# Kernel optimization log

Hardware: AMD Instinct MI355X
Metric: run time of the kernel (lower is better)

## Reference

```python
"""Hybrid bidirectional encoder layer (post-LN with DeepNorm residual scaling).

Per layer:
  h   = x @ w_in                       one combined input projection, columns split into
                                       [pool channels 512 | q latent 384 | kv latent 256 | rope key 32]
  A   = multi-scale centred pooling mixer on the 512 pool channels (4 groups of 128,
        windows 2/4/8/16, mean minus self, per-group linear map, per-channel scale)
  B   = multi-head latent attention (8 heads, low-rank q and kv, decoupled shared rotary key),
        bidirectional, swept over 128-query blocks
  x   = LayerNorm(alpha * x + concat(A, B) @ w_o)
  x   = LayerNorm(alpha * x + SwiGLU(x))
Inputs: x (BATCH, SEQ, D_MODEL) float32, positions (BATCH, SEQ) int32, per-layer weights stacked on a
leading DEPTH axis. Output: (BATCH, SEQ, D_MODEL).
"""
import math
import jax, jax.numpy as jnp
from jax import lax

D_MODEL = 1024
BATCH = 4
SEQ = 4096
DEPTH = 1

MIX_WIDTH = D_MODEL
POOL_WIDTH = D_MODEL // 2
POOL_WINDOWS = (2, 4, 8, 16)
POOL_GROUPS = len(POOL_WINDOWS)
POOL_GROUP_DIM = POOL_WIDTH // POOL_GROUPS

N_HEADS = 8
QK_NOPE_DIM = 64
QK_ROPE_DIM = 32
V_HEAD_DIM = 64
QK_HEAD_DIM = QK_NOPE_DIM + QK_ROPE_DIM
ATTN_WIDTH = N_HEADS * V_HEAD_DIM
Q_LORA_RANK = 384
KV_LORA_RANK = 256
ROPE_THETA = 10000.0
Q_BLOCK = 128

IN_WIDTH = POOL_WIDTH + Q_LORA_RANK + KV_LORA_RANK + QK_ROPE_DIM

FFN_HIDDEN = int(math.ceil(8 * D_MODEL / 3 / 256) * 256)

DEEPNORM_ALPHA = (2.0 * DEPTH) ** 0.25
DEEPNORM_BETA = (8.0 * DEPTH) ** -0.25
LN_EPS = 1e-5
RMS_EPS = 1e-6


def layer_norm(x, g, b):
    xf = x.astype(jnp.float32)
    mu = jnp.mean(xf, axis=-1, keepdims=True)
    var = jnp.mean(jnp.square(xf - mu), axis=-1, keepdims=True)
    y = (xf - mu) * lax.rsqrt(var + LN_EPS) * g.astype(jnp.float32) + b.astype(jnp.float32)
    return y.astype(x.dtype)


def rms_norm(x, g):
    xf = x.astype(jnp.float32)
    y = xf * lax.rsqrt(jnp.mean(jnp.square(xf), axis=-1, keepdims=True) + RMS_EPS)
    return (y * g.astype(jnp.float32)).astype(x.dtype)


def rope_tables(positions):
    inv_freq = 1.0 / (ROPE_THETA ** (jnp.arange(0, QK_ROPE_DIM, 2, dtype=jnp.float32) / QK_ROPE_DIM))
    ang = positions.astype(jnp.float32)[..., None] * inv_freq
    return jnp.cos(ang)[:, :, None, :], jnp.sin(ang)[:, :, None, :]


def apply_rope(t, cos, sin):
    tf = t.astype(jnp.float32)
    t1, t2 = jnp.split(tf, 2, axis=-1)
    out = jnp.concatenate([t1 * cos - t2 * sin, t2 * cos + t1 * sin], axis=-1)
    return out.astype(t.dtype)


def centred_mean_minus_self(u, window):
    s = u.shape[1]
    uf = u.astype(jnp.float32)
    cs = jnp.concatenate([jnp.zeros_like(uf[:, :1]), jnp.cumsum(uf, axis=1)], axis=1)
    idx = jnp.arange(s)
    lo = jnp.clip(idx - window // 2, 0, s)
    hi = jnp.clip(idx + window - window // 2, 0, s)
    win_sum = jnp.take(cs, hi, axis=1) - jnp.take(cs, lo, axis=1)
    count = (hi - lo).astype(jnp.float32)[None, :, None]
    return (win_sum / count - uf).astype(u.dtype)


def pool_mixer(u, pool_w, pool_scale):
    outs = []
    for g, w in enumerate(POOL_WINDOWS):
        ug = u[..., g * POOL_GROUP_DIM:(g + 1) * POOL_GROUP_DIM]
        pg = centred_mean_minus_self(ug, w)
        outs.append(jnp.einsum('bsc,cd->bsd', pg, pool_w[g]))
    return jnp.concatenate(outs, axis=-1) * pool_scale


def mla_mixer(cq, ckv, kr, cos, sin, q_norm_g, w_q_up, kv_norm_g, w_k_up, w_v_up):
    b, s, _ = cq.shape
    cq = rms_norm(cq, q_norm_g)
    q = jnp.einsum('bsr,re->bse', cq, w_q_up).reshape(b, s, N_HEADS, QK_HEAD_DIM)
    q = jnp.concatenate([q[..., :QK_NOPE_DIM], apply_rope(q[..., QK_NOPE_DIM:], cos, sin)], axis=-1)
    ckv = rms_norm(ckv, kv_norm_g)
    k_nope = jnp.einsum('bsr,re->bse', ckv, w_k_up).reshape(b, s, N_HEADS, QK_NOPE_DIM)
    v = jnp.einsum('bsr,re->bse', ckv, w_v_up).reshape(b, s, N_HEADS, V_HEAD_DIM)
    k_rope = apply_rope(kr[:, :, None, :], cos, sin)
    k = jnp.concatenate([k_nope, jnp.broadcast_to(k_rope, (b, s, N_HEADS, QK_ROPE_DIM))], axis=-1)
    scale = QK_HEAD_DIM ** -0.5
    n_blocks = s // Q_BLOCK
    q_blocks = q.reshape(b, n_blocks, Q_BLOCK, N_HEADS, QK_HEAD_DIM).transpose(1, 0, 2, 3, 4)

    def attend(qb):
        scores = jnp.einsum('bqhd,bkhd->bhqk', qb, k).astype(jnp.float32) * scale
        p = jax.nn.softmax(scores, axis=-1).astype(v.dtype)
        return jnp.einsum('bhqk,bkhd->bqhd', p, v)

    out = lax.map(attend, q_blocks)
    return out.transpose(1, 0, 2, 3, 4).reshape(b, s, ATTN_WIDTH)


def setup_inputs(seed: int = 0) -> dict:
    key = jax.random.key(seed)
    ks = jax.random.split(key, 20)
    L = DEPTH

    def w(k, shape, fan_in, gain=1.0):
        return jax.random.normal(k, shape, jnp.float32) * (fan_in ** -0.5) * gain

    x = jax.random.normal(ks[0], (BATCH, SEQ, D_MODEL), jnp.float32)
    positions = jnp.broadcast_to(jnp.arange(SEQ, dtype=jnp.int32)[None, :], (BATCH, SEQ))
    return {
        "x": x,
        "positions": positions,
        "w_in": w(ks[1], (L, D_MODEL, IN_WIDTH), D_MODEL),
        "pool_w": w(ks[2], (L, POOL_GROUPS, POOL_GROUP_DIM, POOL_GROUP_DIM), POOL_GROUP_DIM, DEEPNORM_BETA),
        "pool_scale": 1.0 + 0.01 * jax.random.normal(ks[3], (L, POOL_WIDTH), jnp.float32),
        "q_norm_g": 1.0 + 0.01 * jax.random.normal(ks[4], (L, Q_LORA_RANK), jnp.float32),
        "w_q_up": w(ks[5], (L, Q_LORA_RANK, N_HEADS * QK_HEAD_DIM), Q_LORA_RANK),
        "kv_norm_g": 1.0 + 0.01 * jax.random.normal(ks[6], (L, KV_LORA_RANK), jnp.float32),
        "w_k_up": w(ks[7], (L, KV_LORA_RANK, N_HEADS * QK_NOPE_DIM), KV_LORA_RANK),
        "w_v_up": w(ks[8], (L, KV_LORA_RANK, N_HEADS * V_HEAD_DIM), KV_LORA_RANK, DEEPNORM_BETA),
        "w_o": w(ks[9], (L, MIX_WIDTH, D_MODEL), MIX_WIDTH, DEEPNORM_BETA),
        "ln1_g": 1.0 + 0.01 * jax.random.normal(ks[10], (L, D_MODEL), jnp.float32),
        "ln1_b": 0.01 * jax.random.normal(ks[11], (L, D_MODEL), jnp.float32),
        "w_gate": w(ks[12], (L, D_MODEL, FFN_HIDDEN), D_MODEL, DEEPNORM_BETA),
        "w_up": w(ks[13], (L, D_MODEL, FFN_HIDDEN), D_MODEL, DEEPNORM_BETA),
        "w_down": w(ks[14], (L, FFN_HIDDEN, D_MODEL), FFN_HIDDEN, DEEPNORM_BETA),
        "ln2_g": 1.0 + 0.01 * jax.random.normal(ks[15], (L, D_MODEL), jnp.float32),
        "ln2_b": 0.01 * jax.random.normal(ks[16], (L, D_MODEL), jnp.float32),
    }


def reference(x, positions, w_in, pool_w, pool_scale, q_norm_g, w_q_up, kv_norm_g, w_k_up, w_v_up,
              w_o, ln1_g, ln1_b, w_gate, w_up, w_down, ln2_g, ln2_b):
    cos, sin = rope_tables(positions)
    o_q = POOL_WIDTH
    o_kv = o_q + Q_LORA_RANK
    o_kr = o_kv + KV_LORA_RANK
    for l in range(DEPTH):
        h = jnp.einsum('bsd,de->bse', x, w_in[l])
        pool_out = pool_mixer(h[..., :o_q], pool_w[l], pool_scale[l])
        attn_out = mla_mixer(h[..., o_q:o_kv], h[..., o_kv:o_kr], h[..., o_kr:], cos, sin,
                             q_norm_g[l], w_q_up[l], kv_norm_g[l], w_k_up[l], w_v_up[l])
        mix = jnp.einsum('bse,ed->bsd', jnp.concatenate([pool_out, attn_out], axis=-1), w_o[l])
        x = layer_norm(DEEPNORM_ALPHA * x + mix, ln1_g[l], ln1_b[l])
        gate = jnp.einsum('bsd,df->bsf', x, w_gate[l])
        up = jnp.einsum('bsd,df->bsf', x, w_up[l])
        ffn = jnp.einsum('bsf,fd->bsd', jax.nn.silu(gate) * up, w_down[l])
        x = layer_norm(DEEPNORM_ALPHA * x + ffn, ln2_g[l], ln2_b[l])
    return x
```

## Files before the change

kernel.hip:

```cpp
#include <hip/hip_runtime.h>
#include <hip/hip_cooperative_groups.h>
#include <cstdio>
#include <cstdint>
#include <cmath>
namespace cg = cooperative_groups;
__device__ __forceinline__ int lane_id_v() { int l; asm volatile("v_mbcnt_lo_u32_b32 %0, -1, 0\n\tv_mbcnt_hi_u32_b32 %0, -1, %0" : "=v"(l)); return l; }
namespace pg8 {
#define PG8_LAS __attribute__((address_space(3)))
typedef unsigned short bf16_t;
typedef short bf16x8 __attribute__((ext_vector_type(8)));
typedef float f32x4 __attribute__((ext_vector_type(4)));
typedef unsigned u32x4 __attribute__((ext_vector_type(4)));
constexpr int BM = 256, BK = 64, HALF = 128, HTB = HALF * BK * 2  , STAGE_BYTES = 8 * HTB, NXCD = 8, WGM = 8;

__host__ __device__ __forceinline__ int lds_byte(int r, int c) { const int st = (r >> 4) * 2 + (c >> 5), rr = r & 15, cc = c & 31, ob = rr * 64 + cc * 2; return st * 1024 + (ob ^ (((ob >> 9) & 1) << 5)); }
__host__ __device__ __forceinline__ void stage_rc(int b, int& R, int& C) { const int st = b / 1024, sb = b % 1024, swz = sb ^ (((sb >> 9) & 1) << 5); R = (st >> 1) * 16 + swz / 64; C = (st & 1) * 32 + (swz % 64) / 2; }
__host__ __device__ __forceinline__ int perm32(int rho) { const int n = rho >> 4, i = rho & 15; return 8 * (i >> 2) + 4 * n + (i & 3); }

struct Unit { int pm, pn; };
struct Gemm { const bf16_t* A; const bf16_t* Bt; int M, N, K; };

struct StaticOrder {
    int nM, nN, nwg, G, c;
    __host__ __device__ void init(int M, int N, int G_, int c_) { nM = M / BM; nN = N / BM; nwg = nM * nN; G = G_; c = c_; }
// ... 127 lines not shown
#undef PG8_BAR
#undef PG8_SCHED
}
}

#ifndef MK_PER_PHASE
#define MK_PER_PHASE 0
#endif
constexpr int D = 1024, BATCH = 4, SEQ = 4096, M = BATCH * SEQ;
constexpr int POOLW = 512, QR = 384, KVR = 256, INW = 1184, INWP = 1280;
constexpr int NH = 8, QKD = 96, VD = 64, FF = 2816;
constexpr float ALPHA = 1.189207115002721f, LN_EPS = 1e-5f, RMS_EPS = 1e-6f;
constexpr float SCQ = 0.14724444602590306f;
constexpr size_t MiB = 1u << 20;
constexpr size_t WS_WIN = 1 * MiB, WS_WPOOL = 7 * MiB / 2, WS_WQ = 4 * MiB, WS_WKV = 5 * MiB, WS_WO = 6 * MiB, WS_WGU = 8 * MiB, WS_WD = 19 * MiB;
constexpr size_t WS_XB = 25 * MiB, WS_U = 57 * MiB, WS_CQ = 73 * MiB, WS_CKV = 85 * MiB, WS_KR = 93 * MiB, WS_CS = 94 * MiB, WS_RSTD = 96 * MiB, WS_PG = 97 * MiB;
constexpr size_t WS_CAT = 113 * MiB, WS_Q = 145 * MiB, WS_K = 169 * MiB, WS_VT = 193 * MiB;
constexpr size_t WS_Y1 = 25 * MiB;
constexpr size_t WS_X1B = 209 * MiB;
constexpr size_t WS_HB = 113 * MiB;
constexpr size_t WS_END = 256 * MiB;
static_assert(WS_WD + (size_t)D * FF * 2 <= WS_XB && WS_HB + (size_t)M * FF * 2 <= WS_X1B && WS_X1B + (size_t)M * D * 2 <= WS_END && WS_Y1 + (size_t)M * D * 4 <= WS_KR, "ws map");
constexpr int LDS_BYTES = 147456;
constexpr int NWAVES = 8;

#define LAS __attribute__((address_space(3)))
typedef unsigned short bf16;
typedef unsigned u32x4 __attribute__((ext_vector_type(4)));
typedef unsigned u32x2 __attribute__((ext_vector_type(2)));
typedef float f32x4 __attribute__((ext_vector_type(4)));
typedef float f32x16 __attribute__((ext_vector_type(16)));
typedef short bf16x8 __attribute__((ext_vector_type(8)));

__device__ __forceinline__ unsigned pk2(float lo, float hi) { return pg8::cvt_pk_bf16(lo, hi); }
__device__ __forceinline__ u32x4 pack8(f32x4 a, f32x4 b) { u32x4 w; w.x = pk2(a[0], a[1]); w.y = pk2(a[2], a[3]); w.z = pk2(b[0], b[1]); w.w = pk2(b[2], b[3]); return w; }
__device__ __forceinline__ float bflo(unsigned w) { return __uint_as_float(w << 16); }
__device__ __forceinline__ float bfhi(unsigned w) { return __uint_as_float(w & 0xffff0000u); }
__device__ __forceinline__ float wave_sum(float v) {
#pragma unroll
    for (int o = 1; o < 64; o <<= 1) v += __shfl_xor(v, o);
    return v;
}

#define XB_TMO      128
#define XB_XCNT(j)  (256  + 64 * (j))
#define XB_XSUB(j)  (1280 + 64 * (j))
#define XB_XGEN(j)  (2304 + 64 * (j))
#define XB_TOP      3328
#define XB_TOPGEN   3392
#define XCD_BAR_WORDS 3456
#define XB_SPIN_CAP (1u << 18)

__device__ __forceinline__ unsigned xb_ld(unsigned* p)              { return __hip_atomic_load(p, __ATOMIC_RELAXED, __HIP_MEMORY_SCOPE_AGENT); }
__device__ __forceinline__ unsigned xb_add(unsigned* p, unsigned v) { return __hip_atomic_fetch_add(p, v, __ATOMIC_RELAXED, __HIP_MEMORY_SCOPE_AGENT); }
__device__ __forceinline__ unsigned xb_xcc_id() { return (unsigned)__builtin_amdgcn_s_getreg((3 << 11) | 20) & 0xFu; }
#define XB_SPIN(cond, bar) do { unsigned _sp = 0; while (cond) { __builtin_amdgcn_s_sleep(1); \
    if ((++_sp & 255u) == 0u) { if (xb_ld(&(bar)[XB_TMO])) break; if (_sp > XB_SPIN_CAP) { atomicAdd(&(bar)[XB_TMO], 1u); break; } } } } while (0)

struct XcdBarrier {
    unsigned* bar; unsigned x;
    volatile LAS unsigned* st;
};

__device__ __forceinline__ XcdBarrier xcd_barrier_post(unsigned* bar, volatile LAS unsigned* st, bool t0) {
    XcdBarrier b; b.bar = bar; b.x = xb_xcc_id(); b.st = st;
    if (t0) (void)xb_add(&bar[XB_XCNT(b.x)], 1u);
// ... 117 lines not shown
    }
};
struct EpiResid {
    static constexpr bool PERM = true, AFTER_DRAIN = false; const float* R; float* Y;
    __device__ __forceinline__ void operator()(const f32x4 (&acc)[2][2][4][2], const Unit& u, int wr_, int wc_, int fr_, int fq_) const {
        const int l_ = lane_id_v(), wr = wr_, wc = wc_, fr = l_ & 15, fq = l_ >> 4; (void)fr_; (void)fq_;
        const int row0 = u.pm * 256 + wr * 64 + fr;
#pragma unroll
        for (int ai = 0; ai < 2; ++ai)
#pragma unroll
            for (int m = 0; m < 4; ++m) { const int row = row0 + ai * 128 + m * 16;
#pragma unroll
                for (int bj = 0; bj < 2; ++bj) { const size_t off = (size_t)row * D + u.pn * 256 + bj * 128 + wc * 32 + 8 * fq;
                    const f32x4 r0 = *(const f32x4*)(R + off), r1 = *(const f32x4*)(R + off + 4);
                    *(f32x4*)(Y + off) = r0 * ALPHA + acc[ai][bj][m][0]; *(f32x4*)(Y + off + 4) = r1 * ALPHA + acc[ai][bj][m][1]; } }
    }
};
__device__ __forceinline__ float silu_mul(float g, float up) { return g * __builtin_amdgcn_rcpf(1.f + __builtin_amdgcn_exp2f(-1.4426950408889634f * g)) * up; }
struct EpiSwiGLU {
    static constexpr bool PERM = true, AFTER_DRAIN = false; bf16* HB;
    __device__ __forceinline__ void operator()(const f32x4 (&acc)[2][2][4][2], const Unit& u, int wr_, int wc_, int fr_, int fq_) const {
        const int l_ = lane_id_v(), wr = wr_, wc = wc_, fr = l_ & 15, fq = l_ >> 4; (void)fr_; (void)fq_;
        const int row0 = u.pm * 256 + wr * 64 + fr, c0 = u.pn * 128 + wc * 32 + 8 * fq;
#pragma unroll
        for (int ai = 0; ai < 2; ++ai)
#pragma unroll
            for (int m = 0; m < 4; ++m) { const int row = row0 + ai * 128 + m * 16; f32x4 h0, h1;
#pragma unroll
                for (int e = 0; e < 4; ++e) { h0[e] = silu_mul(acc[ai][0][m][0][e], acc[ai][1][m][0][e]); h1[e] = silu_mul(acc[ai][0][m][1][e], acc[ai][1][m][1][e]); }
                *(u32x4*)(HB + (size_t)row * FF + c0) = pack8(h0, h1); }
    }
};

template <class SRC> __device__ __forceinline__ void tr_item(SRC src, bf16* WT, int ldt, int k0, int n0, LAS float* scr, int lane) {
#pragma unroll 8
    for (int i = 0; i < 32; ++i) { const int kk = 2 * i + (lane >> 5); scr[kk * 33 + (lane & 31)] = src(k0 + kk, n0 + (lane & 31)); }
    asm volatile("s_waitcnt lgkmcnt(0)" ::: "memory");
    const int c = lane & 7;
#pragma unroll
    for (int j = 0; j < 4; ++j) { const int n = (lane >> 3) + 8 * j; const LAS float* s = scr + (8 * c) * 33 + n;
        u32x4 o; o.x = pk2(s[0 * 33], s[1 * 33]); o.y = pk2(s[2 * 33], s[3 * 33]); o.z = pk2(s[4 * 33], s[5 * 33]); o.w = pk2(s[6 * 33], s[7 * 33]);
        *(u32x4*)(WT + (size_t)(n0 + n) * ldt + k0 + 8 * c) = o; }
    asm volatile("s_waitcnt lgkmcnt(0)" ::: "memory");
}
struct Ptrs {
    const float *x, *w_in, *pool_w, *pool_scale, *qg, *w_q_up, *kvg, *w_k_up, *w_v_up, *w_o, *ln1_g, *ln1_b, *w_gate, *w_up, *w_down, *ln2_g, *ln2_b; const int* pos;
    float* out; unsigned char* ws;
};
#define LAUNDER_TID() const int lane = lane_id_v(), t_l = wave * 64 + lane
__device__ __forceinline__ void p0_prologue(const Ptrs& P, LAS unsigned char* lds, int wave) {
    LAUNDER_TID();
    LAS float* scr = (LAS float*)(lds + wave * 16384);
    const int gw = blockIdx.x * NWAVES + wave, NGW = gridDim.x * NWAVES;
    unsigned char* ws = P.ws;
    bf16 *WinT = (bf16*)(ws + WS_WIN), *WpoolT = (bf16*)(ws + WS_WPOOL), *WqT = (bf16*)(ws + WS_WQ), *WkvT = (bf16*)(ws + WS_WKV), *WoT = (bf16*)(ws + WS_WO), *WguT = (bf16*)(ws + WS_WGU), *WdT = (bf16*)(ws + WS_WD);
    constexpr int I_IN = 16 * 40, I_POOL = 8 * 16, I_Q = 6 * 24, I_KV = 4 * 32, I_O = 16 * 32, I_GU = 16 * 176, I_D = 44 * 32;
    constexpr int NITEMS = I_IN + I_POOL + I_Q + I_KV + I_O + I_GU + I_D;
    for (int it = gw; it < NITEMS; it += NGW) {
        int r = it;
        if (r < I_IN) { const int kb = r / 40, nb = r % 40; const float* W = P.w_in;
            tr_item([=](int k, int n) { return n < INW ? W[(size_t)k * INW + n] : 0.f; }, WinT, D, 64 * kb, 32 * nb, scr, lane); continue; } r -= I_IN;
        if (r < I_POOL) { const int kb = r / 16, nb = r % 16; const float* W = P.pool_w; const float* sc = P.pool_scale; const int gk = kb >> 1, gn = nb >> 2;
            tr_item([=](int k, int n) { return gk == gn ? W[(size_t)gk * 16384 + (k & 127) * 128 + (n & 127)] * sc[n] : 0.f; }, WpoolT, 512, 64 * kb, 32 * nb, scr, lane); continue; } r -= I_POOL;
        if (r < I_Q) { const int kb = r / 24, nb = r % 24; const float* W = P.w_q_up; const float* g = P.qg;
            tr_item([=](int k, int n) { const int h = n / 96, d = n - h * 96; int src = n; if (d >= 64) { const int j = d - 64, i = j >> 1; src = h * 96 + 64 + ((j & 1) ? 16 + i : i); }
                return W[(size_t)k * 768 + src] * g[k]; }, WqT, QR, 64 * kb, 32 * nb, scr, lane); continue; } r -= I_Q;
        if (r < I_KV) { const int kb = r / 32, nb = r % 32; const float* Wk = P.w_k_up; const float* Wv = P.w_v_up; const float* g = P.kvg;
            tr_item([=](int k, int n) { return (n < 512 ? Wk[(size_t)k * 512 + n] : Wv[(size_t)k * 512 + n - 512]) * g[k]; }, WkvT, KVR, 64 * kb, 32 * nb, scr, lane); continue; } r -= I_KV;
        if (r < I_O) { const int kb = r / 32, nb = r % 32; const float* W = P.w_o;
            tr_item([=](int k, int n) { return W[(size_t)k * D + n]; }, WoT, D, 64 * kb, 32 * nb, scr, lane); continue; } r -= I_O;
        if (r < I_GU) { const int kb = r / 176, nb = r % 176; const float* Wg = P.w_gate; const float* Wu = P.w_up;
            tr_item([=](int k, int n) { const int pn = n >> 8, w = n & 255; return w < 128 ? Wg[(size_t)k * FF + pn * 128 + w] : Wu[(size_t)k * FF + pn * 128 + w - 128]; }, WguT, D, 64 * kb, 32 * nb, scr, lane); continue; } r -= I_GU;
        { const int kb = r / 32, nb = r % 32; const float* W = P.w_down;
            tr_item([=](int k, int n) { return W[(size_t)k * D + n]; }, WdT, FF, 64 * kb, 32 * nb, scr, lane); }
    }
    bf16* XB = (bf16*)(ws + WS_XB);
    const int gt = blockIdx.x * 512 + t_l, NT = gridDim.x * 512;
    for (int c = gt; c < M * D / 8; c += NT) { const f32x4 a = *(const f32x4*)(P.x + (size_t)c * 8), b = *(const f32x4*)(P.x + (size_t)c * 8 + 4); *(u32x4*)(XB + (size_t)c * 8) = pack8(a, b); }
}

__device__ __forceinline__ void unpack_add(float (&a)[8], u32x4 w) { a[0] += bflo(w.x); a[1] += bfhi(w.x); a[2] += bflo(w.y); a[3] += bfhi(w.y); a[4] += bflo(w.z); a[5] += bfhi(w.z); a[6] += bflo(w.w); a[7] += bfhi(w.w); }
__device__ __forceinline__ float sumsq8(u32x4 w) { float s = 0.f; float v;
    v = bflo(w.x); s += v * v; v = bfhi(w.x); s += v * v; v = bflo(w.y); s += v * v; v = bfhi(w.y); s += v * v; v = bflo(w.z); s += v * v; v = bfhi(w.z); s += v * v; v = bflo(w.w); s += v * v; v = bfhi(w.w); s += v * v; return s; }
__device__ __forceinline__ void rope_cs(int pos, int i, float& c, float& s) {
    const double f = i == 0 ? 1.0 : i == 1 ? 0.5623413251903491 : i == 2 ? 0.31622776601683794 : i == 3 ? 0.1778279410038923 : i == 4 ? 0.1 : i == 5 ? 0.05623413251903491 : i == 6 ? 0.03162277660168379 : i == 7 ? 0.01778279410038923
                   : i == 8 ? 0.01 : i == 9 ? 0.005623413251903491 : i == 10 ? 0.0031622776601683794 : i == 11 ? 0.0017782794100389228 : i == 12 ? 0.001 : i == 13 ? 0.0005623413251903491 : i == 14 ? 0.00031622776601683794 : 0.00017782794100389227;
    const double t = (double)pos * f * 0.15915494309189535;
    const float rev = (float)(t - rint(t));
    c = __builtin_amdgcn_cosf(rev); s = __builtin_amdgcn_sinf(rev);
}
__device__ __forceinline__ void p2_tokens(const Ptrs& P, int wave) {
    LAUNDER_TID(); (void)t_l;
    unsigned char* ws = P.ws;
    const bf16 *U = (const bf16*)(ws + WS_U), *CQ = (const bf16*)(ws + WS_CQ), *CKV = (const bf16*)(ws + WS_CKV), *KR = (const bf16*)(ws + WS_KR);
    bf16 *PG = (bf16*)(ws + WS_PG), *K = (bf16*)(ws + WS_K); float *CS = (float*)(ws + WS_CS), *RSTD = (float*)(ws + WS_RSTD);
    const int gw = blockIdx.x * NWAVES + wave, NGW = gridDim.x * NWAVES;
    for (int m = gw; m < M; m += NGW) {
        const int s = m & (SEQ - 1), b0 = m - s, b = m >> 12;
        { const int g = lane >> 4, w = 2 << g; int lo = s - (w >> 1); if (lo < 0) lo = 0; int hi = s + w - (w >> 1); if (hi > SEQ) hi = SEQ;
          float a[8] = {0.f, 0.f, 0.f, 0.f, 0.f, 0.f, 0.f, 0.f};
          for (int j = lo; j < hi; ++j) unpack_add(a, *(const u32x4*)(U + (size_t)(b0 + j) * POOLW + lane * 8));
          float sf[8] = {0.f, 0.f, 0.f, 0.f, 0.f, 0.f, 0.f, 0.f}; unpack_add(sf, *(const u32x4*)(U + (size_t)m * POOLW + lane * 8));
          const float inv = 1.f / (float)(hi - lo);
          u32x4 o; o.x = pk2(a[0] * inv - sf[0], a[1] * inv - sf[1]); o.y = pk2(a[2] * inv - sf[2], a[3] * inv - sf[3]); o.z = pk2(a[4] * inv - sf[4], a[5] * inv - sf[5]); o.w = pk2(a[6] * inv - sf[6], a[7] * inv - sf[7]);
          *(u32x4*)(PG + (size_t)m * POOLW + lane * 8) = o; }
        { float sq = 0.f; if (lane < 48) sq = sumsq8(*(const u32x4*)(CQ + (size_t)m * QR + lane * 8));
          float sk = 0.f; if (lane < 32) sk = sumsq8(*(const u32x4*)(CKV + (size_t)m * KVR + lane * 8));
          sq = wave_sum(sq); sk = wave_sum(sk);
          if (lane == 0) { RSTD[m * 2] = 1.f / sqrtf(sq * (1.f / QR) + RMS_EPS); RSTD[m * 2 + 1] = 1.f / sqrtf(sk * (1.f / KVR) + RMS_EPS); } }
        { const int hd = lane >> 3, ii = lane & 7, i0 = 2 * ii, i1 = i0 + 1; const int pos = P.pos[m];
          float c0, s0, c1, s1; rope_cs(pos, i0, c0, s0); rope_cs(pos, i1, c1, s1);
          const unsigned w1 = *(const unsigned*)(KR + (size_t)m * 32 + i0), w2 = *(const unsigned*)(KR + (size_t)m * 32 + 16 + i0);
          const float t1a = bflo(w1), t1b = bfhi(w1), t2a = bflo(w2), t2b = bfhi(w2);
          u32x2 o; o.x = pk2(t1a * c0 - t2a * s0, t2a * c0 + t1a * s0); o.y = pk2(t1b * c1 - t2b * s1, t2b * c1 + t1b * s1);
          *(u32x2*)(K + ((size_t)(b * NH + hd) * SEQ + s) * QKD + 64 + 4 * ii) = o;
          if (hd == 0) { float* cs = CS + (size_t)m * 32; cs[i0] = c0; cs[i1] = c1; cs[16 + i0] = s0; cs[16 + i1] = s1; } }
    }
}

template <bool WB> __device__ __forceinline__ void ln_phase(const float* Y, float* O, bf16* OB, const float* g, const float* bta, int wave) {
    LAUNDER_TID(); (void)t_l;
    const int gw = blockIdx.x * NWAVES + wave, NGW = gridDim.x * NWAVES;
    f32x4 gv[4], bv[4];
#pragma unroll
    for (int j = 0; j < 4; ++j) { gv[j] = *((const f32x4*)g + lane + 64 * j); bv[j] = *((const f32x4*)bta + lane + 64 * j); }
    for (int m = gw; m < M; m += NGW) {
        const f32x4* yr = (const f32x4*)(Y + (size_t)m * D) + lane; f32x4 v[4]; float s = 0.f;
#pragma unroll
        for (int j = 0; j < 4; ++j) { v[j] = yr[64 * j]; s += (v[j].x + v[j].y) + (v[j].z + v[j].w); }
        const float mean = wave_sum(s) * (1.f / D); float s2 = 0.f;
#pragma unroll
        for (int j = 0; j < 4; ++j) { v[j] = v[j] - mean; s2 += (v[j].x * v[j].x + v[j].y * v[j].y) + (v[j].z * v[j].z + v[j].w * v[j].w); }
        const float rstd = 1.f / sqrtf(wave_sum(s2) * (1.f / D) + LN_EPS);
#pragma unroll
        for (int j = 0; j < 4; ++j) { const f32x4 o = v[j] * rstd * gv[j] + bv[j]; *((f32x4*)(O + (size_t)m * D) + lane + 64 * j) = o;
            if (WB) { u32x2 w; w.x = pk2(o.x, o.y); w.y = pk2(o.z, o.w); *((u32x2*)(OB + (size_t)m * D) + lane + 64 * j) = w; } }
    }
}

namespace att {
constexpr int KROW = 208, VROW = 144, KT_BYTES = 64 * KROW, VT_BYTES = 64 * VROW, BUF = KT_BYTES + VT_BYTES;
__device__ __forceinline__ bf16x8 pk8(const f32x16& p, int o) {
    u32x4 w; w.x = pk2(p[o + 0], p[o + 1]); w.y = pk2(p[o + 2], p[o + 3]); w.z = pk2(p[o + 4], p[o + 5]); w.w = pk2(p[o + 6], p[o + 7]); return __builtin_bit_cast(bf16x8, w); }
__device__ __forceinline__ void attn_unit(LAS unsigned char* lds, const bf16* Qg, const bf16* Kg, const bf16* VTg, bf16* CAT, int b, int h, int qb, int wave) {
    const int lane = lane_id_v(), wid = wave, tid = wid * 64 + lane, r = lane & 31, hh = lane >> 5;
    const bf16* Qh = Qg + ((size_t)(b * NH + h) * SEQ + qb * 256 + wid * 32) * QKD;
    const bf16* Kh = Kg + (size_t)(b * NH + h) * SEQ * QKD;
    const bf16* Vh = VTg + (size_t)(b * NH + h) * VD * SEQ;
    bf16x8 qf[6];
#pragma unroll
    for (int ks = 0; ks < 6; ++ks) qf[ks] = *(const bf16x8*)(Qh + r * QKD + ks * 16 + hh * 8);
    const int kc1 = 512 + tid;
    const int koff0 = (tid / 12) * KROW + (tid % 12) * 16, koff1 = (kc1 / 12) * KROW + (kc1 % 12) * 16, voff = KT_BYTES + (tid >> 3) * VROW + (tid & 7) * 16;
    const bf16* kg0 = Kh + tid * 8; const bf16* kg1 = Kh + kc1 * 8; const bf16* vg = Vh + (size_t)(tid >> 3) * SEQ + (tid & 7) * 8;
    u32x4 kr0, kr1 = {0u, 0u, 0u, 0u}, vr;
    kr0 = *(const u32x4*)kg0; if (tid < 256) kr1 = *(const u32x4*)kg1; vr = *(const u32x4*)vg;
    *(LAS u32x4*)(lds + koff0) = kr0; if (tid < 256) *(LAS u32x4*)(lds + koff1) = kr1; *(LAS u32x4*)(lds + voff) = vr;
    __syncthreads();
// ... 20 lines not shown
        lsum = lsum * alpha + ps;
#pragma unroll
        for (int e = 0; e < 16; ++e) { o0[e] *= alpha; o1[e] *= alpha; }
        bf16x8 pf[4]; pf[0] = pk8(p0, 0); pf[1] = pk8(p0, 8); pf[2] = pk8(p1, 0); pf[3] = pk8(p1, 8);
#pragma unroll
        for (int ks = 0; ks < 4; ++ks) {
            const bf16x8 v0 = *(const LAS bf16x8*)(cur + vread + ks * 32), v1 = *(const LAS bf16x8*)(cur + vread + 32 * VROW + ks * 32);
            o0 = __builtin_amdgcn_mfma_f32_32x32x16_bf16(v0, pf[ks], o0, 0, 0, 0); o1 = __builtin_amdgcn_mfma_f32_32x32x16_bf16(v1, pf[ks], o1, 0, 0, 0);
        }
        if (more) { LAS unsigned char* nxt = lds + ((t + 1) & 1) * BUF; *(LAS u32x4*)(nxt + koff0) = kr0; if (tid < 256) *(LAS u32x4*)(nxt + koff1) = kr1; *(LAS u32x4*)(nxt + voff) = vr; }
        __syncthreads();
    }
    const float inv = 1.f / (lsum + __shfl_xor(lsum, 32));
    bf16* orow = CAT + (size_t)(b * SEQ + qb * 256 + wid * 32 + r) * D + 512 + h * VD + 4 * hh;
#pragma unroll
    for (int g = 0; g < 4; ++g) {
        u32x2 w; w.x = pk2(o0[4 * g] * inv, o0[4 * g + 1] * inv); w.y = pk2(o0[4 * g + 2] * inv, o0[4 * g + 3] * inv); *(u32x2*)(orow + 8 * g) = w;
        u32x2 w2; w2.x = pk2(o1[4 * g] * inv, o1[4 * g + 1] * inv); w2.y = pk2(o1[4 * g + 2] * inv, o1[4 * g + 3] * inv); *(u32x2*)(orow + 32 + 8 * g) = w2;
    }
}
}

struct Args { const void* in[18]; float* out; unsigned char* ws; int ph_lo, ph_hi; };
constexpr int N_PHASES = 10;
__global__ void __launch_bounds__(NWAVES * 64, 2) mega_fwd(Args args) {
    extern __shared__ __attribute__((aligned(16))) unsigned char lds_raw[];
    LAS unsigned char* lds = (LAS unsigned char*)lds_raw;
    cg::grid_group grid = cg::this_grid();
    const int wave = __builtin_amdgcn_readfirstlane(threadIdx.x >> 6);
    const int G = gridDim.x, cu = blockIdx.x;
    volatile LAS unsigned* MISC = (volatile LAS unsigned*)(lds + 131072);
    if (threadIdx.x < 64) MISC[threadIdx.x] = 0u;
    __syncthreads();
    XcdBarrier bar = xcd_barrier_post((unsigned*)args.ws + 1024, MISC + 8, threadIdx.x == 0);
    Ptrs P;
    P.x = (const float*)args.in[0]; P.pos = (const int*)args.in[1]; P.w_in = (const float*)args.in[2]; P.pool_w = (const float*)args.in[3]; P.pool_scale = (const float*)args.in[4];
    P.qg = (const float*)args.in[5]; P.w_q_up = (const float*)args.in[6]; P.kvg = (const float*)args.in[7]; P.w_k_up = (const float*)args.in[8]; P.w_v_up = (const float*)args.in[9];
    P.w_o = (const float*)args.in[10]; P.ln1_g = (const float*)args.in[11]; P.ln1_b = (const float*)args.in[12]; P.w_gate = (const float*)args.in[13]; P.w_up = (const float*)args.in[14];
    P.w_down = (const float*)args.in[15]; P.ln2_g = (const float*)args.in[16]; P.ln2_b = (const float*)args.in[17]; P.out = args.out; P.ws = args.ws;
    unsigned char* ws = args.ws;
    bf16 *WinT = (bf16*)(ws + WS_WIN), *WpoolT = (bf16*)(ws + WS_WPOOL), *WqT = (bf16*)(ws + WS_WQ), *WkvT = (bf16*)(ws + WS_WKV), *WoT = (bf16*)(ws + WS_WO), *WguT = (bf16*)(ws + WS_WGU), *WdT = (bf16*)(ws + WS_WD);
    bf16 *XB = (bf16*)(ws + WS_XB), *U = (bf16*)(ws + WS_U), *CQ = (bf16*)(ws + WS_CQ), *CKV = (bf16*)(ws + WS_CKV), *KR = (bf16*)(ws + WS_KR), *PG = (bf16*)(ws + WS_PG);
    bf16 *CAT = (bf16*)(ws + WS_CAT), *Qb = (bf16*)(ws + WS_Q), *Kb = (bf16*)(ws + WS_K), *VTb = (bf16*)(ws + WS_VT), *X1B = (bf16*)(ws + WS_X1B), *HB = (bf16*)(ws + WS_HB);
    float *CS = (float*)(ws + WS_CS), *RSTD = (float*)(ws + WS_RSTD), *Y1 = (float*)(ws + WS_Y1);
    const int lo = args.ph_lo, hi = args.ph_hi;
#ifndef MK_MASK
#define MK_MASK 0x3ff
#endif
#define IN(k) (((MK_MASK >> (k)) & 1) && lo <= (k) && (k) < hi)
#define SEAM(k) do { if (IN(k) && IN((k) + 1)) { if ((k) == 0) grid.sync(); else xcd_barrier(bar, wave == 0 && lane_id_v() == 0); } } while (0)
    typedef pg8::StaticOrder SO;
    if (IN(0)) { p0_prologue(P, lds, wave); } SEAM(0);
    if (IN(1)) { pg8::Gemm g{XB, WinT, M, INWP, D}; SO S; S.init(M, INWP, G, cu); EpiInProj E{U, CQ, CKV, KR};
        pg8::gemm_phase<EpiInProj, SO, true, true>(lds, g, S, E, wave); } SEAM(1);
    if (IN(2)) { p2_tokens(P, wave); } SEAM(2);
    if (IN(3)) {
#ifndef MK_P3
#define MK_P3 7
#endif
        if (MK_P3 & 1) { pg8::Gemm g{PG, WpoolT, M, POOLW, POOLW}; SO S; S.init(M, POOLW, G, cu); EpiPlain E{CAT, D}; pg8::gemm_phase<EpiPlain, SO, true, true>(lds, g, S, E, wave); }
        if (MK_P3 & 2) { pg8::Gemm g{CQ, WqT, M, NH * QKD, QR}; SO S; S.init(M, NH * QKD, G, (cu + 128) % G); EpiQ E{Qb, RSTD, CS}; pg8::gemm_phase<EpiQ, SO, true, true>(lds, g, S, E, wave); }
        if (MK_P3 & 4) { pg8::Gemm g{CKV, WkvT, M, 1024, KVR}; SO S; S.init(M, 1024, G, cu); EpiKV E{Kb, VTb, RSTD}; pg8::gemm_phase<EpiKV, SO, true, true>(lds, g, S, E, wave); }
    } SEAM(3);
    if (IN(4)) {
        const int xcd = cu & 7, slot = cu >> 3;
        for (int uidx = slot; uidx < 64; uidx += (G >> 3)) { const int bh = xcd * 4 + (uidx >> 4), qb = uidx & 15;
            att::attn_unit(lds, Qb, Kb, VTb, CAT, bh >> 3, bh & 7, qb, wave); }
    } SEAM(4);
    if (IN(5)) { pg8::Gemm g{CAT, WoT, M, D, D}; SO S; S.init(M, D, G, cu); EpiResid E{P.x, Y1}; pg8::gemm_phase<EpiResid, SO, true, true>(lds, g, S, E, wave); } SEAM(5);
    if (IN(6)) { ln_phase<true>(Y1, Y1, X1B, P.ln1_g, P.ln1_b, wave); } SEAM(6);
    if (IN(7)) { pg8::Gemm g{X1B, WguT, M, 2 * FF, D}; SO S; S.init(M, 2 * FF, G, cu); EpiSwiGLU E{HB}; pg8::gemm_phase<EpiSwiGLU, SO, true, true>(lds, g, S, E, wave); } SEAM(7);
    if (IN(8)) { pg8::Gemm g{HB, WdT, M, D, FF}; SO S; S.init(M, D, G, cu); EpiResid E{Y1, P.out}; pg8::gemm_phase<EpiResid, SO, true, true>(lds, g, S, E, wave); } SEAM(8);
    if (IN(9)) { ln_phase<false>(P.out, P.out, nullptr, P.ln2_g, P.ln2_b, wave); }
#undef IN
#undef SEAM
}

extern "C" void kernel_launch(void* const* d_in, const int* in_sizes, int n_in, void* d_out, int out_size, void* d_ws, size_t ws_size, hipStream_t stream) {
    static int grid = 0;
    if (grid == 0) {
        if (n_in != 18 || in_sizes[0] != M * D || out_size != M * D || ws_size < WS_END) { fprintf(stderr, "kernel_launch: unexpected shapes (n_in %d, ws %zu)\n", n_in, ws_size); grid = -1; return; }
        int dev = 0, cus = 0, per_cu = 0;
        hipGetDevice(&dev); hipDeviceGetAttribute(&cus, hipDeviceAttributeMultiprocessorCount, dev);
        if (hipFuncSetAttribute((const void*)mega_fwd, hipFuncAttributeMaxDynamicSharedMemorySize, LDS_BYTES) != hipSuccess) { fprintf(stderr, "kernel_launch: hipFuncSetAttribute failed\n"); grid = -1; return; }
        if (hipOccupancyMaxActiveBlocksPerMultiprocessor(&per_cu, (const void*)mega_fwd, NWAVES * 64, LDS_BYTES) != hipSuccess || per_cu < 1) { fprintf(stderr, "kernel_launch: occupancy query says %d blocks per CU\n", per_cu); grid = -1; return; }
        grid = cus;
        if (grid > 256) grid = 256;
    }
    if (grid < 0) return;
    if (hipMemsetAsync(d_ws, 0, 65536, stream) != hipSuccess) { fprintf(stderr, "kernel_launch: memset failed\n"); return; }
    Args a{};
    for (int i = 0; i < 18; ++i) a.in[i] = d_in[i];
    a.out = (float*)d_out; a.ws = (unsigned char*)d_ws;
#if MK_PER_PHASE
    for (int p = 0; p < N_PHASES; ++p) { a.ph_lo = p; a.ph_hi = p + 1; void* kargs[] = {&a};
        hipError_t e = hipLaunchCooperativeKernel((const void*)mega_fwd, dim3(grid), dim3(NWAVES * 64), kargs, LDS_BYTES, stream);
        if (e != hipSuccess) { fprintf(stderr, "kernel_launch: cooperative launch (phase %d) failed: %s\n", p, hipGetErrorString(e)); break; } }
#else
    a.ph_lo = 0; a.ph_hi = N_PHASES; void* kargs[] = {&a};
    hipError_t e = hipLaunchCooperativeKernel((const void*)mega_fwd, dim3(grid), dim3(NWAVES * 64), kargs, LDS_BYTES, stream);
    if (e != hipSuccess) fprintf(stderr, "kernel_launch: cooperative launch failed: %s (grid %d)\n", hipGetErrorString(e), grid);
#endif
}
```

Baseline: 853.9 us.

## Read kernel args lazily from kernarg segment and batch loads in prologue and token phase

After: 825.0 us. -3.4%, faster.

```diff
diff --git a/kernel.hip b/kernel.hip
--- a/kernel.hip
+++ b/kernel.hip
@@ -183,6 +183,11 @@
 typedef float f32x16 __attribute__((ext_vector_type(16)));
 typedef short bf16x8 __attribute__((ext_vector_type(8)));
 
+typedef __attribute__((address_space(4))) const unsigned char* kptr_t;
+template <class T> __device__ __forceinline__ T karg(int byte_off) { kptr_t p = (kptr_t)__builtin_amdgcn_kernarg_segment_ptr(); asm volatile("" : "+s"(p)); return *(__attribute__((address_space(4))) const T*)(p + byte_off); }
+#define KIN(i) karg<const float*>(8 * (i))
+#define KOUT() karg<float*>(144)
+#define KWS() karg<unsigned char*>(152)
 __device__ __forceinline__ unsigned pk2(float lo, float hi) { return pg8::cvt_pk_bf16(lo, hi); }
 __device__ __forceinline__ u32x4 pack8(f32x4 a, f32x4 b) { u32x4 w; w.x = pk2(a[0], a[1]); w.y = pk2(a[2], a[3]); w.z = pk2(b[0], b[1]); w.w = pk2(b[2], b[3]); return w; }
 __device__ __forceinline__ float bflo(unsigned w) { return __uint_as_float(w << 16); }
@@ -366,51 +371,49 @@
     }
 };
 
-template <class SRC> __device__ __forceinline__ void tr_item(SRC src, bf16* WT, int ldt, int k0, int n0, LAS float* scr, int lane) {
-#pragma unroll 8
-    for (int i = 0; i < 32; ++i) { const int kk = 2 * i + (lane >> 5); scr[kk * 33 + (lane & 31)] = src(k0 + kk, n0 + (lane & 31)); }
-    asm volatile("s_waitcnt lgkmcnt(0)" ::: "memory");
-    const int c = lane & 7;
-#pragma unroll
-    for (int j = 0; j < 4; ++j) { const int n = (lane >> 3) + 8 * j; const LAS float* s = scr + (8 * c) * 33 + n;
-        u32x4 o; o.x = pk2(s[0 * 33], s[1 * 33]); o.y = pk2(s[2 * 33], s[3 * 33]); o.z = pk2(s[4 * 33], s[5 * 33]); o.w = pk2(s[6 * 33], s[7 * 33]);
-        *(u32x4*)(WT + (size_t)(n0 + n) * ldt + k0 + 8 * c) = o; }
-    asm volatile("s_waitcnt lgkmcnt(0)" ::: "memory");
-}
-struct Ptrs {
-    const float *x, *w_in, *pool_w, *pool_scale, *qg, *w_q_up, *kvg, *w_k_up, *w_v_up, *w_o, *ln1_g, *ln1_b, *w_gate, *w_up, *w_down, *ln2_g, *ln2_b; const int* pos;
-    float* out; unsigned char* ws;
-};
 #define LAUNDER_TID() const int lane = lane_id_v(), t_l = wave * 64 + lane
-__device__ __forceinline__ void p0_prologue(const Ptrs& P, LAS unsigned char* lds, int wave) {
+__device__ __forceinline__ void p0_prologue(LAS unsigned char* lds, int wave) {
     LAUNDER_TID();
     LAS float* scr = (LAS float*)(lds + wave * 16384);
     const int gw = blockIdx.x * NWAVES + wave, NGW = gridDim.x * NWAVES;
-    unsigned char* ws = P.ws;
+    unsigned char* ws = KWS();
     bf16 *WinT = (bf16*)(ws + WS_WIN), *WpoolT = (bf16*)(ws + WS_WPOOL), *WqT = (bf16*)(ws + WS_WQ), *WkvT = (bf16*)(ws + WS_WKV), *WoT = (bf16*)(ws + WS_WO), *WguT = (bf16*)(ws + WS_WGU), *WdT = (bf16*)(ws + WS_WD);
     constexpr int I_IN = 16 * 40, I_POOL = 8 * 16, I_Q = 6 * 24, I_KV = 4 * 32, I_O = 16 * 32, I_GU = 16 * 176, I_D = 44 * 32;
     constexpr int NITEMS = I_IN + I_POOL + I_Q + I_KV + I_O + I_GU + I_D;
     for (int it = gw; it < NITEMS; it += NGW) {
-        int r = it;
-        if (r < I_IN) { const int kb = r / 40, nb = r % 40; const float* W = P.w_in;
-            tr_item([=](int k, int n) { return n < INW ? W[(size_t)k * INW + n] : 0.f; }, WinT, D, 64 * kb, 32 * nb, scr, lane); continue; } r -= I_IN;
-        if (r < I_POOL) { const int kb = r / 16, nb = r % 16; const float* W = P.pool_w; const float* sc = P.pool_scale; const int gk = kb >> 1, gn = nb >> 2;
-            tr_item([=](int k, int n) { return gk == gn ? W[(size_t)gk * 16384 + (k & 127) * 128 + (n & 127)] * sc[n] : 0.f; }, WpoolT, 512, 64 * kb, 32 * nb, scr, lane); continue; } r -= I_POOL;
-        if (r < I_Q) { const int kb = r / 24, nb = r % 24; const float* W = P.w_q_up; const float* g = P.qg;
-            tr_item([=](int k, int n) { const int h = n / 96, d = n - h * 96; int src = n; if (d >= 64) { const int j = d - 64, i = j >> 1; src = h * 96 + 64 + ((j & 1) ? 16 + i : i); }
-                return W[(size_t)k * 768 + src] * g[k]; }, WqT, QR, 64 * kb, 32 * nb, scr, lane); continue; } r -= I_Q;
-        if (r < I_KV) { const int kb = r / 32, nb = r % 32; const float* Wk = P.w_k_up; const float* Wv = P.w_v_up; const float* g = P.kvg;
-            tr_item([=](int k, int n) { return (n < 512 ? Wk[(size_t)k * 512 + n] : Wv[(size_t)k * 512 + n - 512]) * g[k]; }, WkvT, KVR, 64 * kb, 32 * nb, scr, lane); continue; } r -= I_KV;
-        if (r < I_O) { const int kb = r / 32, nb = r % 32; const float* W = P.w_o;
-            tr_item([=](int k, int n) { return W[(size_t)k * D + n]; }, WoT, D, 64 * kb, 32 * nb, scr, lane); continue; } r -= I_O;
-        if (r < I_GU) { const int kb = r / 176, nb = r % 176; const float* Wg = P.w_gate; const float* Wu = P.w_up;
-            tr_item([=](int k, int n) { const int pn = n >> 8, w = n & 255; return w < 128 ? Wg[(size_t)k * FF + pn * 128 + w] : Wu[(size_t)k * FF + pn * 128 + w - 128]; }, WguT, D, 64 * kb, 32 * nb, scr, lane); continue; } r -= I_GU;
-        { const int kb = r / 32, nb = r % 32; const float* W = P.w_down;
-            tr_item([=](int k, int n) { return W[(size_t)k * D + n]; }, WdT, FF, 64 * kb, 32 * nb, scr, lane); }
+        int r = it; const float* Wp; int ldw; const float* ksc = nullptr; int ksrc0, kdst0, n0; bf16* WT; int ldt; bool zero = false; const int nl = lane & 31; int col; float nsc = 1.f;
+        if (r < I_IN) { const int kb = r / 40, nb = r % 40; Wp = KIN(2); ldw = INW; ksrc0 = kdst0 = 64 * kb; n0 = 32 * nb; WT = WinT; ldt = D; col = n0 + nl; zero = n0 >= INW; }
+        else if ((r -= I_IN) < I_POOL) { const int kb = r / 16, nb = r % 16, gk = kb >> 1, gn = nb >> 2; Wp = KIN(3) + gk * 16384; ldw = 128; ksrc0 = (64 * kb) & 127; kdst0 = 64 * kb; n0 = 32 * nb; WT = WpoolT; ldt = 512;
+            col = (n0 + nl) & 127; nsc = KIN(4)[n0 + nl]; zero = gk != gn; }
+        else if ((r -= I_POOL) < I_Q) { const int kb = r / 24, nb = r % 24; Wp = KIN(6); ldw = 768; ksc = KIN(5); ksrc0 = kdst0 = 64 * kb; n0 = 32 * nb; WT = WqT; ldt = QR;
+            const int n = n0 + nl, h = n / 96, d = n - h * 96; col = n; if (d >= 64) { const int j = d - 64, i = j >> 1; col = h * 96 + 64 + ((j & 1) ? 16 + i : i); } }
+        else if ((r -= I_Q) < I_KV) { const int kb = r / 32, nb = r % 32; n0 = 32 * nb; Wp = n0 < 512 ? KIN(8) : KIN(9); ldw = 512; ksc = KIN(7); ksrc0 = kdst0 = 64 * kb; WT = WkvT; ldt = KVR; col = (n0 + nl) & 511; }
+        else if ((r -= I_KV) < I_O) { const int kb = r / 32, nb = r % 32; Wp = KIN(10); ldw = D; ksrc0 = kdst0 = 64 * kb; n0 = 32 * nb; WT = WoT; ldt = D; col = n0 + nl; }
+        else if ((r -= I_O) < I_GU) { const int kb = r / 176, nb = r % 176; n0 = 32 * nb; const int pn = n0 >> 8, w = n0 & 255; Wp = w < 128 ? KIN(13) : KIN(14); ldw = FF; ksrc0 = kdst0 = 64 * kb; WT = WguT; ldt = D; col = pn * 128 + (w & 127) + nl; }
+        else { r -= I_GU; const int kb = r / 32, nb = r % 32; Wp = KIN(15); ldw = D; ksrc0 = kdst0 = 64 * kb; n0 = 32 * nb; WT = WdT; ldt = FF; col = n0 + nl; }
+        float tv[32];
+        const float* wl = Wp + (size_t)(ksrc0 + (lane >> 5)) * ldw + col;
+#pragma unroll
+        for (int i = 0; i < 32; ++i) tv[i] = zero ? 0.f : wl[(size_t)(2 * i) * ldw];
+        if (ksc) {
+#pragma unroll
+            for (int i = 0; i < 32; ++i) tv[i] *= ksc[ksrc0 + 2 * i + (lane >> 5)];
+        }
+#pragma unroll
+        for (int i = 0; i < 32; ++i) scr[(2 * i + (lane >> 5)) * 33 + nl] = tv[i] * nsc;
+        asm volatile("s_waitcnt lgkmcnt(0)" ::: "memory");
+        const int c = lane & 7;
+#pragma unroll
+        for (int j = 0; j < 4; ++j) { const int n = (lane >> 3) + 8 * j; const LAS float* sp = scr + (8 * c) * 33 + n;
+            u32x4 o; o.x = pk2(sp[0 * 33], sp[1 * 33]); o.y = pk2(sp[2 * 33], sp[3 * 33]); o.z = pk2(sp[4 * 33], sp[5 * 33]); o.w = pk2(sp[6 * 33], sp[7 * 33]);
+            *(u32x4*)(WT + (size_t)(n0 + n) * ldt + kdst0 + 8 * c) = o; }
+        asm volatile("s_waitcnt lgkmcnt(0)" ::: "memory");
     }
     bf16* XB = (bf16*)(ws + WS_XB);
     const int gt = blockIdx.x * 512 + t_l, NT = gridDim.x * 512;
-    for (int c = gt; c < M * D / 8; c += NT) { const f32x4 a = *(const f32x4*)(P.x + (size_t)c * 8), b = *(const f32x4*)(P.x + (size_t)c * 8 + 4); *(u32x4*)(XB + (size_t)c * 8) = pack8(a, b); }
+    const float* xin = KIN(0);
+#pragma unroll 4
+    for (int c = gt; c < M * D / 8; c += NT) { const f32x4 a = *(const f32x4*)(xin + (size_t)c * 8), b = *(const f32x4*)(xin + (size_t)c * 8 + 4); *(u32x4*)(XB + (size_t)c * 8) = pack8(a, b); }
 }
 
 __device__ __forceinline__ void unpack_add(float (&a)[8], u32x4 w) { a[0] += bflo(w.x); a[1] += bfhi(w.x); a[2] += bflo(w.y); a[3] += bfhi(w.y); a[4] += bflo(w.z); a[5] += bfhi(w.z); a[6] += bflo(w.w); a[7] += bfhi(w.w); }
@@ -423,28 +426,35 @@
     const float rev = (float)(t - rint(t));
     c = __builtin_amdgcn_cosf(rev); s = __builtin_amdgcn_sinf(rev);
 }
-__device__ __forceinline__ void p2_tokens(const Ptrs& P, int wave) {
+__device__ __forceinline__ void p2_tokens(int wave) {
     LAUNDER_TID(); (void)t_l;
-    unsigned char* ws = P.ws;
+    unsigned char* ws = KWS(); const int* posp = karg<const int*>(8);
     const bf16 *U = (const bf16*)(ws + WS_U), *CQ = (const bf16*)(ws + WS_CQ), *CKV = (const bf16*)(ws + WS_CKV), *KR = (const bf16*)(ws + WS_KR);
     bf16 *PG = (bf16*)(ws + WS_PG), *K = (bf16*)(ws + WS_K); float *CS = (float*)(ws + WS_CS), *RSTD = (float*)(ws + WS_RSTD);
     const int gw = blockIdx.x * NWAVES + wave, NGW = gridDim.x * NWAVES;
     for (int m = gw; m < M; m += NGW) {
         const int s = m & (SEQ - 1), b0 = m - s, b = m >> 12;
-        { const int g = lane >> 4, w = 2 << g; int lo = s - (w >> 1); if (lo < 0) lo = 0; int hi = s + w - (w >> 1); if (hi > SEQ) hi = SEQ;
+        const int g = lane >> 4, w = 2 << g, hw = w >> 1;
+        u32x4 wv[16];
+#pragma unroll
+        for (int jj = 0; jj < 16; ++jj) { const int j = s - hw + jj; const bool ok = (jj < w) && (j >= 0) && (j < SEQ); wv[jj] = *(const u32x4*)(U + (size_t)(b0 + (ok ? j : s)) * POOLW + lane * 8); }
+        const u32x4 selfw = *(const u32x4*)(U + (size_t)m * POOLW + lane * 8);
+        const u32x4 cqw = *(const u32x4*)(CQ + (size_t)m * QR + (lane < 48 ? lane : 47) * 8);
+        const u32x4 ckw = *(const u32x4*)(CKV + (size_t)m * KVR + (lane & 31) * 8);
+        const int hd = lane >> 3, ii = lane & 7, i0 = 2 * ii, i1 = i0 + 1; const int pos = posp[m];
+        const unsigned w1 = *(const unsigned*)(KR + (size_t)m * 32 + i0), w2 = *(const unsigned*)(KR + (size_t)m * 32 + 16 + i0);
+        { int lo = s - hw; if (lo < 0) lo = 0; int hi = s + w - hw; if (hi > SEQ) hi = SEQ;
           float a[8] = {0.f, 0.f, 0.f, 0.f, 0.f, 0.f, 0.f, 0.f};
-          for (int j = lo; j < hi; ++j) unpack_add(a, *(const u32x4*)(U + (size_t)(b0 + j) * POOLW + lane * 8));
-          float sf[8] = {0.f, 0.f, 0.f, 0.f, 0.f, 0.f, 0.f, 0.f}; unpack_add(sf, *(const u32x4*)(U + (size_t)m * POOLW + lane * 8));
+#pragma unroll
+          for (int jj = 0; jj < 16; ++jj) { const int j = s - hw + jj; const bool ok = (jj < w) && (j >= 0) && (j < SEQ); u32x4 t = wv[jj]; if (!ok) t = (u32x4){0u, 0u, 0u, 0u}; unpack_add(a, t); }
+          float sf[8] = {0.f, 0.f, 0.f, 0.f, 0.f, 0.f, 0.f, 0.f}; unpack_add(sf, selfw);
           const float inv = 1.f / (float)(hi - lo);
           u32x4 o; o.x = pk2(a[0] * inv - sf[0], a[1] * inv - sf[1]); o.y = pk2(a[2] * inv - sf[2], a[3] * inv - sf[3]); o.z = pk2(a[4] * inv - sf[4], a[5] * inv - sf[5]); o.w = pk2(a[6] * inv - sf[6], a[7] * inv - sf[7]);
           *(u32x4*)(PG + (size_t)m * POOLW + lane * 8) = o; }
-        { float sq = 0.f; if (lane < 48) sq = sumsq8(*(const u32x4*)(CQ + (size_t)m * QR + lane * 8));
-          float sk = 0.f; if (lane < 32) sk = sumsq8(*(const u32x4*)(CKV + (size_t)m * KVR + lane * 8));
+        { float sq = lane < 48 ? sumsq8(cqw) : 0.f, sk = lane < 32 ? sumsq8(ckw) : 0.f;
           sq = wave_sum(sq); sk = wave_sum(sk);
           if (lane == 0) { RSTD[m * 2] = 1.f / sqrtf(sq * (1.f / QR) + RMS_EPS); RSTD[m * 2 + 1] = 1.f / sqrtf(sk * (1.f / KVR) + RMS_EPS); } }
-        { const int hd = lane >> 3, ii = lane & 7, i0 = 2 * ii, i1 = i0 + 1; const int pos = P.pos[m];
-          float c0, s0, c1, s1; rope_cs(pos, i0, c0, s0); rope_cs(pos, i1, c1, s1);
-          const unsigned w1 = *(const unsigned*)(KR + (size_t)m * 32 + i0), w2 = *(const unsigned*)(KR + (size_t)m * 32 + 16 + i0);
+        { float c0, s0, c1, s1; rope_cs(pos, i0, c0, s0); rope_cs(pos, i1, c1, s1);
           const float t1a = bflo(w1), t1b = bfhi(w1), t2a = bflo(w2), t2b = bfhi(w2);
           u32x2 o; o.x = pk2(t1a * c0 - t2a * s0, t2a * c0 + t1a * s0); o.y = pk2(t1b * c1 - t2b * s1, t2b * c1 + t1b * s1);
           *(u32x2*)(K + ((size_t)(b * NH + hd) * SEQ + s) * QKD + 64 + 4 * ii) = o;
@@ -458,6 +468,7 @@
     f32x4 gv[4], bv[4];
 #pragma unroll
     for (int j = 0; j < 4; ++j) { gv[j] = *((const f32x4*)g + lane + 64 * j); bv[j] = *((const f32x4*)bta + lane + 64 * j); }
+#pragma unroll 2
     for (int m = gw; m < M; m += NGW) {
         const f32x4* yr = (const f32x4*)(Y + (size_t)m * D) + lane; f32x4 v[4]; float s = 0.f;
 #pragma unroll
@@ -544,46 +555,38 @@
     volatile LAS unsigned* MISC = (volatile LAS unsigned*)(lds + 131072);
     if (threadIdx.x < 64) MISC[threadIdx.x] = 0u;
     __syncthreads();
-    XcdBarrier bar = xcd_barrier_post((unsigned*)args.ws + 1024, MISC + 8, threadIdx.x == 0);
-    Ptrs P;
-    P.x = (const float*)args.in[0]; P.pos = (const int*)args.in[1]; P.w_in = (const float*)args.in[2]; P.pool_w = (const float*)args.in[3]; P.pool_scale = (const float*)args.in[4];
-    P.qg = (const float*)args.in[5]; P.w_q_up = (const float*)args.in[6]; P.kvg = (const float*)args.in[7]; P.w_k_up = (const float*)args.in[8]; P.w_v_up = (const float*)args.in[9];
-    P.w_o = (const float*)args.in[10]; P.ln1_g = (const float*)args.in[11]; P.ln1_b = (const float*)args.in[12]; P.w_gate = (const float*)args.in[13]; P.w_up = (const float*)args.in[14];
-    P.w_down = (const float*)args.in[15]; P.ln2_g = (const float*)args.in[16]; P.ln2_b = (const float*)args.in[17]; P.out = args.out; P.ws = args.ws;
-    unsigned char* ws = args.ws;
-    bf16 *WinT = (bf16*)(ws + WS_WIN), *WpoolT = (bf16*)(ws + WS_WPOOL), *WqT = (bf16*)(ws + WS_WQ), *WkvT = (bf16*)(ws + WS_WKV), *WoT = (bf16*)(ws + WS_WO), *WguT = (bf16*)(ws + WS_WGU), *WdT = (bf16*)(ws + WS_WD);
-    bf16 *XB = (bf16*)(ws + WS_XB), *U = (bf16*)(ws + WS_U), *CQ = (bf16*)(ws + WS_CQ), *CKV = (bf16*)(ws + WS_CKV), *KR = (bf16*)(ws + WS_KR), *PG = (bf16*)(ws + WS_PG);
-    bf16 *CAT = (bf16*)(ws + WS_CAT), *Qb = (bf16*)(ws + WS_Q), *Kb = (bf16*)(ws + WS_K), *VTb = (bf16*)(ws + WS_VT), *X1B = (bf16*)(ws + WS_X1B), *HB = (bf16*)(ws + WS_HB);
-    float *CS = (float*)(ws + WS_CS), *RSTD = (float*)(ws + WS_RSTD), *Y1 = (float*)(ws + WS_Y1);
-    const int lo = args.ph_lo, hi = args.ph_hi;
+    (void)xcd_barrier_post((unsigned*)KWS() + 1024, MISC + 8, threadIdx.x == 0);
+    const int lo = karg<int>(160), hi = karg<int>(164); (void)args;
 #ifndef MK_MASK
 #define MK_MASK 0x3ff
 #endif
+#define WSP(T, off) ((T*)(KWS() + (off)))
 #define IN(k) (((MK_MASK >> (k)) & 1) && lo <= (k) && (k) < hi)
-#define SEAM(k) do { if (IN(k) && IN((k) + 1)) { if ((k) == 0) grid.sync(); else xcd_barrier(bar, wave == 0 && lane_id_v() == 0); } } while (0)
+#ifndef MK_REP
+#define MK_REP 0
+#endif
+#define REP(k) (((MK_REP >> (k)) & 1) + 1)
+#define SEAM(k) do { if (IN(k) && IN((k) + 1)) { if ((k) == 0) grid.sync(); else { XcdBarrier bar_; bar_.bar = (unsigned*)KWS() + 1024; bar_.x = xb_xcc_id(); bar_.st = MISC + 8; xcd_barrier(bar_, wave == 0 && lane_id_v() == 0); } } } while (0)
     typedef pg8::StaticOrder SO;
-    if (IN(0)) { p0_prologue(P, lds, wave); } SEAM(0);
-    if (IN(1)) { pg8::Gemm g{XB, WinT, M, INWP, D}; SO S; S.init(M, INWP, G, cu); EpiInProj E{U, CQ, CKV, KR};
+    if (IN(0)) { p0_prologue(lds, wave); } SEAM(0);
+    if (IN(1)) for (int rep_ = 0; rep_ < REP(1); ++rep_) { pg8::Gemm g{WSP(bf16, WS_XB), WSP(bf16, WS_WIN), M, INWP, D}; SO S; S.init(M, INWP, G, cu); EpiInProj E{WSP(bf16, WS_U), WSP(bf16, WS_CQ), WSP(bf16, WS_CKV), WSP(bf16, WS_KR)};
         pg8::gemm_phase<EpiInProj, SO, true, true>(lds, g, S, E, wave); } SEAM(1);
-    if (IN(2)) { p2_tokens(P, wave); } SEAM(2);
-    if (IN(3)) {
-#ifndef MK_P3
-#define MK_P3 7
-#endif
-        if (MK_P3 & 1) { pg8::Gemm g{PG, WpoolT, M, POOLW, POOLW}; SO S; S.init(M, POOLW, G, cu); EpiPlain E{CAT, D}; pg8::gemm_phase<EpiPlain, SO, true, true>(lds, g, S, E, wave); }
-        if (MK_P3 & 2) { pg8::Gemm g{CQ, WqT, M, NH * QKD, QR}; SO S; S.init(M, NH * QKD, G, (cu + 128) % G); EpiQ E{Qb, RSTD, CS}; pg8::gemm_phase<EpiQ, SO, true, true>(lds, g, S, E, wave); }
-        if (MK_P3 & 4) { pg8::Gemm g{CKV, WkvT, M, 1024, KVR}; SO S; S.init(M, 1024, G, cu); EpiKV E{Kb, VTb, RSTD}; pg8::gemm_phase<EpiKV, SO, true, true>(lds, g, S, E, wave); }
+    if (IN(2)) { p2_tokens(wave); } SEAM(2);
+    if (IN(3)) for (int rep_ = 0; rep_ < REP(3); ++rep_) {
+        { pg8::Gemm g{WSP(bf16, WS_PG), WSP(bf16, WS_WPOOL), M, POOLW, POOLW}; SO S; S.init(M, POOLW, G, cu); EpiPlain E{WSP(bf16, WS_CAT), D}; pg8::gemm_phase<EpiPlain, SO, true, true>(lds, g, S, E, wave); }
+        { pg8::Gemm g{WSP(bf16, WS_CQ), WSP(bf16, WS_WQ), M, NH * QKD, QR}; SO S; S.init(M, NH * QKD, G, (cu + 128) % G); EpiQ E{WSP(bf16, WS_Q), WSP(float, WS_RSTD), WSP(float, WS_CS)}; pg8::gemm_phase<EpiQ, SO, true, true>(lds, g, S, E, wave); }
+        { pg8::Gemm g{WSP(bf16, WS_CKV), WSP(bf16, WS_WKV), M, 1024, KVR}; SO S; S.init(M, 1024, G, cu); EpiKV E{WSP(bf16, WS_K), WSP(bf16, WS_VT), WSP(float, WS_RSTD)}; pg8::gemm_phase<EpiKV, SO, true, true>(lds, g, S, E, wave); }
     } SEAM(3);
-    if (IN(4)) {
+    if (IN(4)) for (int rep_ = 0; rep_ < REP(4); ++rep_) {
         const int xcd = cu & 7, slot = cu >> 3;
         for (int uidx = slot; uidx < 64; uidx += (G >> 3)) { const int bh = xcd * 4 + (uidx >> 4), qb = uidx & 15;
-            att::attn_unit(lds, Qb, Kb, VTb, CAT, bh >> 3, bh & 7, qb, wave); }
+            att::attn_unit(lds, WSP(bf16, WS_Q), WSP(bf16, WS_K), WSP(bf16, WS_VT), WSP(bf16, WS_CAT), bh >> 3, bh & 7, qb, wave); }
     } SEAM(4);
-    if (IN(5)) { pg8::Gemm g{CAT, WoT, M, D, D}; SO S; S.init(M, D, G, cu); EpiResid E{P.x, Y1}; pg8::gemm_phase<EpiResid, SO, true, true>(lds, g, S, E, wave); } SEAM(5);
-    if (IN(6)) { ln_phase<true>(Y1, Y1, X1B, P.ln1_g, P.ln1_b, wave); } SEAM(6);
-    if (IN(7)) { pg8::Gemm g{X1B, WguT, M, 2 * FF, D}; SO S; S.init(M, 2 * FF, G, cu); EpiSwiGLU E{HB}; pg8::gemm_phase<EpiSwiGLU, SO, true, true>(lds, g, S, E, wave); } SEAM(7);
-    if (IN(8)) { pg8::Gemm g{HB, WdT, M, D, FF}; SO S; S.init(M, D, G, cu); EpiResid E{Y1, P.out}; pg8::gemm_phase<EpiResid, SO, true, true>(lds, g, S, E, wave); } SEAM(8);
-    if (IN(9)) { ln_phase<false>(P.out, P.out, nullptr, P.ln2_g, P.ln2_b, wave); }
+    if (IN(5)) for (int rep_ = 0; rep_ < REP(5); ++rep_) { pg8::Gemm g{WSP(bf16, WS_CAT), WSP(bf16, WS_WO), M, D, D}; SO S; S.init(M, D, G, cu); EpiResid E{KIN(0), WSP(float, WS_Y1)}; pg8::gemm_phase<EpiResid, SO, true, true>(lds, g, S, E, wave); } SEAM(5);
+    if (IN(6)) { ln_phase<true>(WSP(float, WS_Y1), WSP(float, WS_Y1), WSP(bf16, WS_X1B), KIN(11), KIN(12), wave); } SEAM(6);
+    if (IN(7)) for (int rep_ = 0; rep_ < REP(7); ++rep_) { pg8::Gemm g{WSP(bf16, WS_X1B), WSP(bf16, WS_WGU), M, 2 * FF, D}; SO S; S.init(M, 2 * FF, G, cu); EpiSwiGLU E{WSP(bf16, WS_HB)}; pg8::gemm_phase<EpiSwiGLU, SO, true, true>(lds, g, S, E, wave); } SEAM(7);
+    if (IN(8)) for (int rep_ = 0; rep_ < REP(8); ++rep_) { pg8::Gemm g{WSP(bf16, WS_HB), WSP(bf16, WS_WD), M, D, FF}; SO S; S.init(M, D, G, cu); EpiResid E{WSP(float, WS_Y1), KOUT()}; pg8::gemm_phase<EpiResid, SO, true, true>(lds, g, S, E, wave); } SEAM(8);
+    if (IN(9)) { ln_phase<false>(KOUT(), KOUT(), nullptr, KIN(16), KIN(17), wave); }
 #undef IN
 #undef SEAM
 }
```
